# Kernel optimization log

Hardware: AMD Instinct MI355X
Metric: run time of the kernel (lower is better)

Reference implementation:

```python
"""Hybrid post-norm (DeepNorm) decoder layer with three parallel causal token mixers and learned gated merge.

Inputs:
  x         (BATCH, SEQ, D_MODEL)      residual stream
  mem       (BATCH, MEM_LEN, D_MODEL)  fixed memory tokens (shared by all layers)
  positions (BATCH, SEQ) int32         absolute positions for rotary
  weights   stacked with a leading DEPTH axis
Output:
  (BATCH, SEQ, D_MODEL)

Per layer:
  z = x @ W_in  (one combined projection, columns partitioned among all mixers + gates)
  A: differential attention (8 heads, two softmax maps each, partial rotary on first 1/4 of q/k dims)
  B: chunked causal spatial gating (gMLP SGU, chunks of 128, 8 channel groups, lower-triangular W_s)
  C: cross-attention into memory tokens (4 heads, no positional scheme)
  m = sum_b sigmoid(gate_b) * (branch_b @ W_b);  x = LN(alpha*x + m @ W_out)
  x = LN(alpha*x + SwiGLU(x))
"""
import math
import jax, jax.numpy as jnp
from jax import lax
import numpy as np

D_MODEL = 1024
BATCH = 4
SEQ = 8192
DEPTH = 1

DA_HEADS = 8
DA_HEAD_DIM = 64
DA_V_DIM = 2 * DA_HEAD_DIM
DA_QK_WIDTH = DA_HEADS * 2 * DA_HEAD_DIM
DA_V_WIDTH = DA_HEADS * DA_V_DIM
ROPE_THETA = 500000.0
ROT_DIM = DA_HEAD_DIM // 4
Q_BLOCK = 128
SG_GROUPS = 8
SG_CHUNK = 128
SG_WIDTH = 1024
SG_GROUP_DIM = SG_WIDTH // SG_GROUPS
MEM_LEN = 256
XA_HEADS = 4
XA_HEAD_DIM = 256
XA_WIDTH = XA_HEADS * XA_HEAD_DIM
N_BRANCHES = 3
D_FF = int(math.ceil(8 * D_MODEL / 3 / 256)) * 256
ALPHA = (2 * DEPTH) ** 0.25
BETA = (8 * DEPTH) ** -0.25
LN_EPS = 1e-5
RMS_EPS = 1e-5

SPLIT_SIZES = (DA_QK_WIDTH, DA_QK_WIDTH, DA_V_WIDTH, SG_WIDTH, SG_WIDTH, XA_WIDTH, N_BRANCHES * D_MODEL)
SPLIT_POINTS = [int(i) for i in np.cumsum(SPLIT_SIZES)[:-1]]
IN_WIDTH = int(sum(SPLIT_SIZES))


def layer_norm(x, g, b):
    xf = x.astype(jnp.float32)
    mu = jnp.mean(xf, axis=-1, keepdims=True)
    var = jnp.mean(jnp.square(xf - mu), axis=-1, keepdims=True)
    y = (xf - mu) * lax.rsqrt(var + LN_EPS) * g.astype(jnp.float32) + b.astype(jnp.float32)
    return y.astype(x.dtype)


def rms_norm(x, g):
    xf = x.astype(jnp.float32)
    y = xf * lax.rsqrt(jnp.mean(jnp.square(xf), axis=-1, keepdims=True) + RMS_EPS) * g.astype(jnp.float32)
    return y.astype(x.dtype)


def apply_partial_rope(t, cos, sin):
    half = ROT_DIM // 2
    t1 = t[..., :half].astype(jnp.float32)
    t2 = t[..., half:ROT_DIM].astype(jnp.float32)
    rot = jnp.concatenate([t1 * cos - t2 * sin, t2 * cos + t1 * sin], axis=-1).astype(t.dtype)
    return jnp.concatenate([rot, t[..., ROT_DIM:]], axis=-1)


def diff_attention(q, k, v, lam):
    B, H, _, S, dh = q.shape
    dv = v.shape[-1]
    nblk = S // Q_BLOCK
    scale = dh ** -0.5
    qb = q.reshape(B, H, 2, nblk, Q_BLOCK, dh).transpose(3, 0, 1, 2, 4, 5)
    kpos = jnp.arange(S)

    def one_block(args):
        qblk, start = args
        s = jnp.einsum('bhmqd,bhmkd->bhmqk', qblk, k).astype(jnp.float32) * scale
        qpos = start + jnp.arange(Q_BLOCK)
        causal = kpos[None, :] <= qpos[:, None]
        p = jax.nn.softmax(jnp.where(causal, s, -jnp.inf), axis=-1)
        w = p[:, :, 0] - lam * p[:, :, 1]
        return jnp.einsum('bhqk,bhkd->bhqd', w.astype(v.dtype), v)

    starts = jnp.arange(nblk) * Q_BLOCK
    out = lax.map(one_block, (qb, starts))
    return out.transpose(1, 2, 0, 3, 4).reshape(B, H, S, dv)


def spatial_gating(u, v, w_s, b_s, norm_g, norm_b):
    B, S, _ = u.shape
    nc = S // SG_CHUNK
    v = layer_norm(v, norm_g, norm_b)
    vc = v.reshape(B, nc, SG_CHUNK, SG_GROUPS, SG_GROUP_DIM)
    causal = jnp.tril(jnp.ones((SG_CHUNK, SG_CHUNK), dtype=bool))
    ws = jnp.where(causal[None], w_s, jnp.zeros_like(w_s))
    s = jnp.einsum('gts,bcsgd->bctgd', ws, vc) + b_s.T[None, None, :, :, None]
    return u * s.reshape(B, S, SG_WIDTH)


def memory_cross_attention(xq, mem_kv):
    B, S, _ = xq.shape
    M = mem_kv.shape[1]
    q = xq.reshape(B, S, XA_HEADS, XA_HEAD_DIM)
    k, v = jnp.split(mem_kv, 2, axis=-1)
    k = k.reshape(B, M, XA_HEADS, XA_HEAD_DIM)
    v = v.reshape(B, M, XA_HEADS, XA_HEAD_DIM)
    s = jnp.einsum('bshd,bmhd->bhsm', q, k).astype(jnp.float32) * (XA_HEAD_DIM ** -0.5)
    p = jax.nn.softmax(s, axis=-1).astype(v.dtype)
    return jnp.einsum('bhsm,bmhd->bshd', p, v).reshape(B, S, XA_WIDTH)


def setup_inputs(seed: int = 0) -> dict:
    key = jax.random.key(seed)
    ks = jax.random.split(key, 32)
    f32 = jnp.float32
    L, D = DEPTH, D_MODEL

    def nrm(k, shape, scale):
        return jax.random.normal(k, shape, f32) * scale

    x = nrm(ks[0], (BATCH, SEQ, D), 1.0)
    mem = nrm(ks[1], (BATCH, MEM_LEN, D), 1.0)
    offsets = jax.random.randint(ks[2], (BATCH, 1), 0, 1024, dtype=jnp.int32)
    positions = (jnp.arange(SEQ, dtype=jnp.int32)[None, :] + offsets).astype(jnp.int32)
    return {
        "x": x,
        "mem": mem,
        "positions": positions,
        "w_in": nrm(ks[3], (L, D, IN_WIDTH), D ** -0.5),
        "lambda_q1": nrm(ks[4], (L, DA_HEAD_DIM), 0.1),
        "lambda_k1": nrm(ks[5], (L, DA_HEAD_DIM), 0.1),
        "lambda_q2": nrm(ks[6], (L, DA_HEAD_DIM), 0.1),
        "lambda_k2": nrm(ks[7], (L, DA_HEAD_DIM), 0.1),
        "da_subln_g": 1.0 + nrm(ks[8], (L, DA_V_DIM), 0.02),
        "sg_norm_g": 1.0 + nrm(ks[9], (L, SG_WIDTH), 0.02),
        "sg_norm_b": nrm(ks[10], (L, SG_WIDTH), 0.02),
        "sg_w_s": nrm(ks[11], (L, SG_GROUPS, SG_CHUNK, SG_CHUNK), SG_CHUNK ** -0.5),
        "sg_b_s": 1.0 + nrm(ks[12], (L, SG_GROUPS, SG_CHUNK), 0.1),
        "w_mem_kv": nrm(ks[13], (L, D, 2 * XA_WIDTH), D ** -0.5),
        "w_br_attn": nrm(ks[14], (L, DA_V_WIDTH, D), DA_V_WIDTH ** -0.5),
        "w_br_sg": nrm(ks[15], (L, SG_WIDTH, D), SG_WIDTH ** -0.5),
        "w_br_mem": nrm(ks[16], (L, XA_WIDTH, D), XA_WIDTH ** -0.5),
        "w_out": nrm(ks[17], (L, D, D), BETA * D ** -0.5),
        "ln1_g": 1.0 + nrm(ks[18], (L, D), 0.02),
        "ln1_b": nrm(ks[19], (L, D), 0.02),
        "w_ffn_in": nrm(ks[20], (L, D, 2 * D_FF), D ** -0.5),
        "w_ffn_out": nrm(ks[21], (L, D_FF, D), BETA * D_FF ** -0.5),
        "ln2_g": 1.0 + nrm(ks[22], (L, D), 0.02),
        "ln2_b": nrm(ks[23], (L, D), 0.02),
    }


def reference(x, mem, positions, w_in, lambda_q1, lambda_k1, lambda_q2, lambda_k2, da_subln_g,
              sg_norm_g, sg_norm_b, sg_w_s, sg_b_s, w_mem_kv, w_br_attn, w_br_sg, w_br_mem, w_out,
              ln1_g, ln1_b, w_ffn_in, w_ffn_out, ln2_g, ln2_b):
    B, S, D = x.shape
    f32 = jnp.float32
    half = ROT_DIM // 2
    inv_freq = ROPE_THETA ** (-jnp.arange(half, dtype=f32) * 2.0 / ROT_DIM)
    ang = positions.astype(f32)[..., None] * inv_freq
    cos = jnp.cos(ang)[:, :, None, None, :]
    sin = jnp.sin(ang)[:, :, None, None, :]

    for l in range(DEPTH):
        lambda_init = 0.8 - 0.6 * math.exp(-0.3 * l)
        z = x @ w_in[l]
        q, k, v, su, sv, xq, gl = jnp.split(z, SPLIT_POINTS, axis=-1)

        q = apply_partial_rope(q.reshape(B, S, DA_HEADS, 2, DA_HEAD_DIM), cos, sin)
        k = apply_partial_rope(k.reshape(B, S, DA_HEADS, 2, DA_HEAD_DIM), cos, sin)
        q = q.transpose(0, 2, 3, 1, 4)
        k = k.transpose(0, 2, 3, 1, 4)
        va = v.reshape(B, S, DA_HEADS, DA_V_DIM).transpose(0, 2, 1, 3)
        lam = (jnp.exp(jnp.sum(lambda_q1[l].astype(f32) * lambda_k1[l].astype(f32)))
               - jnp.exp(jnp.sum(lambda_q2[l].astype(f32) * lambda_k2[l].astype(f32)))
               + lambda_init)
        o_da = diff_attention(q, k, va, lam)
        o_da = rms_norm(o_da, da_subln_g[l]) * (1.0 - lambda_init)
        o_da = o_da.transpose(0, 2, 1, 3).reshape(B, S, DA_V_WIDTH)

        o_sg = spatial_gating(jax.nn.gelu(su), jax.nn.gelu(sv), sg_w_s[l], sg_b_s[l],
                              sg_norm_g[l], sg_norm_b[l])

        o_xa = memory_cross_attention(xq, mem @ w_mem_kv[l])

        g = jax.nn.sigmoid(gl).reshape(B, S, N_BRANCHES, D)
        merged = (g[:, :, 0] * (o_da @ w_br_attn[l])
                  + g[:, :, 1] * (o_sg @ w_br_sg[l])
                  + g[:, :, 2] * (o_xa @ w_br_mem[l]))
        x = layer_norm(ALPHA * x + merged @ w_out[l], ln1_g[l], ln1_b[l])

        a, b = jnp.split(x @ w_ffn_in[l], 2, axis=-1)
        x = layer_norm(ALPHA * x + (jax.nn.silu(a) * b) @ w_ffn_out[l], ln2_g[l], ln2_b[l])
    return x
```

## Files before the change

kernel.hip:

```cpp
#include <hip/hip_runtime.h>
#include <hip/hip_cooperative_groups.h>
#include <cstdio>
#include <cstdint>
namespace cg = cooperative_groups;
namespace pg8 {
#define PG8_LAS __attribute__((address_space(3)))
typedef unsigned short bf16_t;
typedef short bf16x8 __attribute__((ext_vector_type(8)));
typedef float f32x4 __attribute__((ext_vector_type(4)));
typedef unsigned u32x4 __attribute__((ext_vector_type(4)));
constexpr int BM = 256, BK = 64, HALF = 128, HTB = HALF * BK * 2  , STAGE_BYTES = 8 * HTB, NXCD = 8, WGM = 8;

__host__ __device__ __forceinline__ int lds_byte(int r, int c) { const int st = (r >> 4) * 2 + (c >> 5), rr = r & 15, cc = c & 31, ob = rr * 64 + cc * 2; return st * 1024 + (ob ^ (((ob >> 9) & 1) << 5)); }
__host__ __device__ __forceinline__ void stage_rc(int b, int& R, int& C) { const int st = b / 1024, sb = b % 1024, swz = sb ^ (((sb >> 9) & 1) << 5); R = (st >> 1) * 16 + swz / 64; C = (st & 1) * 32 + (swz % 64) / 2; }
__host__ __device__ __forceinline__ int perm32(int rho) { const int n = rho >> 4, i = rho & 15; return 8 * (i >> 2) + 4 * n + (i & 3); }

struct Unit { int pm, pn; };
struct Gemm { const bf16_t* A; const bf16_t* Bt; int M, N, K; };

struct StaticOrder {
    int nM, nN, nwg, G, c;
    __host__ __device__ void init(int M, int N, int G_, int c_) { nM = M / BM; nN = N / BM; nwg = nM * nN; G = G_; c = c_; }
    __host__ __device__ bool next(int i, Unit& u) const {
        const long L = (long)i * G + c; if (L >= nwg) return false;
// ... 124 lines not shown
#undef PG8_WAIT_V
#undef PG8_WAIT_L
#undef PG8_BAR
#undef PG8_SCHED
}
}

constexpr int BATCH = 4, SEQ = 8192, DM = 1024, MTOK = BATCH * SEQ;
constexpr int MEMLEN = 256, DFF = 2816, NIN = 9216;
constexpr float ALPHA_RES = 1.189207115002721f;
constexpr float LOG2E = 1.4426950408889634f;
constexpr float QSCALE = 0.125f * LOG2E;
constexpr float XQSCALE = 0.0625f * LOG2E;
constexpr size_t MiB = 1u << 20, SLOT = 64 * MiB, SLOT_ELEMS = SLOT / 2;
constexpr size_t WS_WIN = 0, WS_WMKV = 18 * MiB, WS_WBR = 22 * MiB, WS_WOUT = 28 * MiB, WS_WFFI = 30 * MiB, WS_WFFO = 41 * MiB,
                 WS_MKV = 47 * MiB, WS_MEMB = 51 * MiB, WS_ROPE = 53 * MiB, WS_CTL = 56 * MiB, CTL_BYTES = 16384;
constexpr int LDS_BYTES = 147456, LDS_CTL_OFF = 147456 - 64;

typedef unsigned short bf16_t;
typedef short bf16x8 __attribute__((ext_vector_type(8)));
typedef short s16x4 __attribute__((ext_vector_type(4)));
typedef float f32x4 __attribute__((ext_vector_type(4)));
typedef float f32x16 __attribute__((ext_vector_type(16)));
typedef unsigned u32x4 __attribute__((ext_vector_type(4)));
typedef unsigned u32x2 __attribute__((ext_vector_type(2)));
#define LAS __attribute__((address_space(3)))
typedef LAS const char* lds_cptr;

__device__ __forceinline__ float bf2f(unsigned short b) { return __uint_as_float((unsigned)b << 16); }
__device__ __forceinline__ float bflo(unsigned w) { return __uint_as_float(w << 16); }
__device__ __forceinline__ float bfhi(unsigned w) { return __uint_as_float(w & 0xffff0000u); }
// ... 188 lines not shown
    return __uint_as_float(rr[0]) + __uint_as_float(rr[1]);
}
__device__ __forceinline__ void scale_rows(f32x16 (&o)[4], LAS float* wsf, float fac, int r32, int hi) {
    if (hi == 0) wsf[r32] = fac;
#pragma unroll
    for (int g = 0; g < 4; ++g) {
        const f32x4 a4 = *(LAS const f32x4*)(wsf + 8 * g + 4 * hi);
#pragma unroll
        for (int j = 0; j < 4; ++j)
#pragma unroll
            for (int db = 0; db < 4; ++db) o[db][4 * g + j] *= a4[j];
    }
}
#define SCHED_PIN() __builtin_amdgcn_sched_barrier(0)
__device__ __forceinline__ float max3f(float a, float b, float c) { return __builtin_fmaxf(__builtin_fmaxf(a, b), c); }
__device__ __forceinline__ void softmax_pv(f32x16& p0, f32x16& p1, f32x16& negm, float& l, f32x16 (&o)[4], LAS float* wsf, lds_cptr vp, bool first, int r32, int hi) {
    s16x4 va[8], vb[8];
#define RDV(buf, db) _Pragma("unroll") for (int ks = 0; ks < 4; ++ks) { buf[2 * ks] = vtr(vp + (db) * 4096 + ks * 1024); buf[2 * ks + 1] = vtr(vp + (db) * 4096 + ks * 1024 + 512); }
#define VF(buf, ks) ((bf16x8){buf[2 * (ks)][0], buf[2 * (ks)][1], buf[2 * (ks)][2], buf[2 * (ks)][3], buf[2 * (ks) + 1][0], buf[2 * (ks) + 1][1], buf[2 * (ks) + 1][2], buf[2 * (ks) + 1][3]})
#define PVM(buf, db) _Pragma("unroll") for (int ks = 0; ks < 4; ++ks) o[db] = __builtin_amdgcn_mfma_f32_32x32x16_bf16(__builtin_bit_cast(bf16x8, pw[ks]), VF(buf, ks), o[db], 0, 0, 0);
    RDV(va, 0)
    SCHED_PIN();
    float ra = max3f(p0[0], p0[1], p1[0]), rb = max3f(p0[2], p0[3], p1[1]);
    ra = max3f(ra, p1[2], p1[3]);
#pragma unroll
    for (int r = 4; r < 16; r += 4) { ra = max3f(ra, p0[r], p0[r + 1]); rb = max3f(rb, p0[r + 2], p0[r + 3]); ra = max3f(ra, p1[r], p1[r + 1]); rb = max3f(rb, p1[r + 2], p1[r + 3]); }
    const float rm = swapmax(__builtin_fmaxf(ra, rb));
    if (first) {
#pragma unroll
        for (int r = 0; r < 16; ++r) { p0[r] -= rm; p1[r] -= rm; negm[r] = -rm; }
    } else if (__any(rm > 8.0f)) {
        const float dl = __builtin_fmaxf(rm, 0.f);
#pragma unroll
        for (int r = 0; r < 16; ++r) { p0[r] -= dl; p1[r] -= dl; negm[r] -= dl; }
        const float alpha = fexp2(-dl);
        l *= alpha;
        scale_rows(o, wsf, alpha, r32, hi);
    }
    float s0 = 0.f, s1 = 0.f;
#pragma unroll
    for (int r = 0; r < 16; ++r) { p0[r] = fexp2(p0[r]); p1[r] = fexp2(p1[r]); s0 += p0[r]; s1 += p1[r]; }
    l += s0 + s1;
    u32x4 pw[4];
#pragma unroll
    for (int j = 0; j < 4; ++j) { pw[0][j] = pk(p0[2 * j], p0[2 * j + 1]); pw[1][j] = pk(p0[8 + 2 * j], p0[8 + 2 * j + 1]); pw[2][j] = pk(p1[2 * j], p1[2 * j + 1]); pw[3][j] = pk(p1[8 + 2 * j], p1[8 + 2 * j + 1]); }
    SCHED_PIN();
    RDV(vb, 1)
    SCHED_PIN();
    PVM(va, 0)
    SCHED_PIN();
    RDV(va, 2)
    SCHED_PIN();
    PVM(vb, 1)
    SCHED_PIN();
    RDV(vb, 3)
    SCHED_PIN();
    PVM(va, 2)
    SCHED_PIN();
    PVM(vb, 3)
#undef RDV
#undef VF
#undef PVM
}

constexpr int WSF_OFF = 139264;
constexpr int COMB_OFF = 65536, COMB_STRIDE = 136;

__device__ __forceinline__ void diff_unit(LAS unsigned char* l3, const bf16_t* Q, const bf16_t* K, const bf16_t* V, bf16_t* O, int b, int h, int qb, float lam, const float* subg) {
    int tid = threadIdx.x; asm volatile("" : "+v"(tid));
    const int lane = tid & 63, r32 = lane & 31, hi = lane >> 5;
    const int wid = __builtin_amdgcn_readfirstlane(tid >> 6), map = wid & 1, qblk = wid >> 1;
    const long rowbase = (long)b * SEQ; const int q0 = qb * 128;
    const int NT = (q0 + 128) / 64;
    LAS float* wsf = (LAS float*)(l3 + WSF_OFF) + wid * 32;
    const bf16_t* ksrc = K + (rowbase + lane) * 1024 + h * 128 + wid * 8;
    const bf16_t* vsrc = V + (rowbase + 16 * (wid & 3) + (lane >> 2)) * 1024 + h * 128 + (wid >> 2) * 32 + (lane & 3) * 8;
    const int kdst = wid * 1024 + lane * 16, vdst = 16384 + wid * 1024 + lane * 16;
    const bf16_t* Qw = Q + (rowbase + q0 + qblk * 32 + r32) * 1024 + h * 128 + map * 64;
    bf16x8 qr[4];
#pragma unroll
    for (int d0 = 0; d0 < 4; ++d0) qr[d0] = *(const bf16x8*)(Qw + d0 * 16 + hi * 8);
    const lds_cptr kp = (lds_cptr)l3 + map * 8192 + hi * 1024 + r32 * 16;
    const lds_cptr vp = (lds_cptr)l3 + 16384 + ((lane >> 4) & 1) * 32 + (lane & 3) * 8 + (4 * hi + ((lane & 15) >> 2)) * 64;
    float l = 0.f;
    f32x16 o[4], negm;
#pragma unroll
    for (int r = 0; r < 16; ++r) negm[r] = 0.f;
#pragma unroll
    for (int db = 0; db < 4; ++db)
#pragma unroll
        for (int r = 0; r < 16; ++r) o[db][r] = 0.f;
    u32x4 sk0, sk1, sv0, sv1;
    sk0 = *(const u32x4*)(ksrc); sk1 = *(const u32x4*)(ksrc + 64); sv0 = *(const u32x4*)(vsrc); sv1 = *(const u32x4*)(vsrc + 64);
    *(LAS u32x4*)(l3 + kdst) = sk0; *(LAS u32x4*)(l3 + kdst + 8192) = sk1; *(LAS u32x4*)(l3 + vdst) = sv0; *(LAS u32x4*)(l3 + vdst + 8192) = sv1;
    asm volatile("" :: "v"(qr[0]), "v"(qr[1]), "v"(qr[2]), "v"(qr[3]));
    __syncthreads();
    const int qlast = q0 + qblk * 32 + 31, qg = q0 + qblk * 32 + r32;
    for (int t = 0; t < NT; ++t) {
        const int cur = (t & 1) * 32768, nxt = 32768 - cur;
        const bool more = (t + 1 < NT);
        if (more) { const size_t adv = (size_t)(t + 1) * 64 * 1024;
            sk0 = *(const u32x4*)(ksrc + adv); sk1 = *(const u32x4*)(ksrc + adv + 64); sv0 = *(const u32x4*)(vsrc + adv); sv1 = *(const u32x4*)(vsrc + adv + 64); }
        if (t * 64 <= qlast) {
            f32x16 p0, p1;
            bf16x8 kf[8];
#pragma unroll
            for (int d0 = 0; d0 < 4; ++d0) { kf[2 * d0] = *(LAS const bf16x8*)(kp + cur + d0 * 2048); kf[2 * d0 + 1] = *(LAS const bf16x8*)(kp + cur + d0 * 2048 + 512); }
            SCHED_PIN();
            p0 = __builtin_amdgcn_mfma_f32_32x32x16_bf16(kf[0], qr[0], negm, 0, 0, 0);
            p1 = __builtin_amdgcn_mfma_f32_32x32x16_bf16(kf[1], qr[0], negm, 0, 0, 0);
#pragma unroll
            for (int d0 = 1; d0 < 4; ++d0) {
                p0 = __builtin_amdgcn_mfma_f32_32x32x16_bf16(kf[2 * d0], qr[d0], p0, 0, 0, 0);
                p1 = __builtin_amdgcn_mfma_f32_32x32x16_bf16(kf[2 * d0 + 1], qr[d0], p1, 0, 0, 0);
            }
            if (t >= NT - 2) {
                const int kb = t * 64 + 4 * hi;
#pragma unroll
                for (int r = 0; r < 16; ++r) { const int kv = kb + (r & 3) + 8 * (r >> 2); if (kv > qg) p0[r] = -INFINITY; if (kv + 32 > qg) p1[r] = -INFINITY; }
            }
            softmax_pv(p0, p1, negm, l, o, wsf, vp + cur, t == 0, r32, hi);
        }
        if (more) { *(LAS u32x4*)(l3 + nxt + kdst) = sk0; *(LAS u32x4*)(l3 + nxt + kdst + 8192) = sk1; *(LAS u32x4*)(l3 + nxt + vdst) = sv0; *(LAS u32x4*)(l3 + nxt + vdst + 8192) = sv1; }
        __syncthreads();
    }
    l = swapsum(l);
    scale_rows(o, wsf, 1.0f / l, r32, hi);
    LAS float* X = (LAS float*)(l3 + COMB_OFF) + qblk * (32 * COMB_STRIDE);
    if (map == 1) {
#pragma unroll
        for (int db = 0; db < 4; ++db)
#pragma unroll
            for (int r = 0; r < 16; ++r) X[crow(r, hi) * COMB_STRIDE + 32 * db + r32] = o[db][r];
    }
    __syncthreads();
    if (map == 0) {
#pragma unroll
        for (int db = 0; db < 4; ++db)
#pragma unroll
            for (int r = 0; r < 16; ++r) { const int idx = crow(r, hi) * COMB_STRIDE + 32 * db + r32; X[idx] = o[db][r] - lam * X[idx]; }
        const int q = lane >> 1, half = lane & 1;
        const LAS float* xr = X + q * COMB_STRIDE + half * 4;
// ... 52 lines not shown
        __syncthreads();
        f32x16 p0, p1;
#pragma unroll
        for (int dg = 0; dg < 4; ++dg) {
            bf16x8 qf[4], k0[4], k1[4];
#pragma unroll
            for (int j = 0; j < 4; ++j) { const int d0 = dg * 4 + j; qf[j] = *(LAS const bf16x8*)(qp + d0 * 4096); k0[j] = *(LAS const bf16x8*)(kp + d0 * 2048); k1[j] = *(LAS const bf16x8*)(kp + d0 * 2048 + 512); }
            SCHED_PIN();
#pragma unroll
            for (int j = 0; j < 4; ++j) {
                if (dg == 0 && j == 0) { p0 = __builtin_amdgcn_mfma_f32_32x32x16_bf16(k0[j], qf[j], negm, 0, 0, 0); p1 = __builtin_amdgcn_mfma_f32_32x32x16_bf16(k1[j], qf[j], negm, 0, 0, 0); }
                else { p0 = __builtin_amdgcn_mfma_f32_32x32x16_bf16(k0[j], qf[j], p0, 0, 0, 0); p1 = __builtin_amdgcn_mfma_f32_32x32x16_bf16(k1[j], qf[j], p1, 0, 0, 0); }
            }
            SCHED_PIN();
        }
        softmax_pv(p0, p1, negm, l, o, wsf, vp, t == 0, r32, hi);
        __syncthreads();
    }
    l = swapsum(l);
    scale_rows(o, wsf, 1.0f / l, r32, hi);
    int r32o = r32; asm volatile("" : "+v"(r32o));
    bf16_t* ob = O + (rowbase + q0 + qblk * 32) * 1024 + hh * 256 + half * 128 + r32o;
#pragma unroll
    for (int db = 0; db < 4; ++db)
#pragma unroll
        for (int r = 0; r < 16; ++r) ob[(size_t)crow(r, hi) * 1024 + 32 * db] = (bf16_t)(pk(o[db][r], 0.f) & 0xffffu);
}

constexpr int SG_V_OFF = 0, SG_ST_OFF = 32768;
__device__ __forceinline__ void sgu_unit(LAS unsigned char* l3, bf16_t* SU, const bf16_t* SV, int chunk, const float* Ws, const float* Bs, const float* gam, const float* bet) {
    int tid = threadIdx.x; asm volatile("" : "+v"(tid));
    const int lane = tid & 63, r32 = lane & 31, hi = lane >> 5;
    const int wid = __builtin_amdgcn_readfirstlane(tid >> 6);
    LAS float* st = (LAS float*)(l3 + SG_ST_OFF);
    const size_t R0 = (size_t)chunk * 128;
    for (int rr = 0; rr < 16; ++rr) {
        const int row = wid * 16 + rr;
        const bf16_t* p = SV + (R0 + row) * 1024 + lane * 8;
        const u32x4 a = *(const u32x4*)p, c = *(const u32x4*)(p + 512);
        float v[16] = {bflo(a.x), bfhi(a.x), bflo(a.y), bfhi(a.y), bflo(a.z), bfhi(a.z), bflo(a.w), bfhi(a.w), bflo(c.x), bfhi(c.x), bflo(c.y), bfhi(c.y), bflo(c.z), bfhi(c.z), bflo(c.w), bfhi(c.w)};
        float s = 0.f;
#pragma unroll
        for (int j = 0; j < 16; ++j) s += v[j];
        const float mean = wave_sum(s) * (1.0f / 1024.0f);
        float q = 0.f;
#pragma unroll
        for (int j = 0; j < 16; ++j) { const float d = v[j] - mean; q += d * d; }
        const float rstd = 1.0f / sqrtf(wave_sum(q) * (1.0f / 1024.0f) + 1e-5f);
        if (lane == 0) { st[row * 2] = mean; st[row * 2 + 1] = rstd; }
    }
    __syncthreads();
    const int tb = wid >> 1, dh = wid & 1;
    const lds_cptr vp = (lds_cptr)l3 + SG_V_OFF + ((lane >> 4) & 1) * 32 + (lane & 3) * 8 + (4 * hi + ((lane & 15) >> 2)) * 64;
    for (int g = 0; g < 8; ++g) {
        {
            const int s = tid >> 2, db = tid & 3;
            const float mean = st[s * 2], rstd = st[s * 2 + 1];
            const bf16_t* p = SV + (R0 + s) * 1024 + g * 128 + db * 32;
            const float* gp = gam + g * 128 + db * 32; const float* bp = bet + g * 128 + db * 32;
#pragma unroll
            for (int c = 0; c < 4; ++c) {
                const u32x4 a = *(const u32x4*)(p + c * 8);
                const f32x4 g0 = *(const f32x4*)(gp + c * 8), g1 = *(const f32x4*)(gp + c * 8 + 4), b0 = *(const f32x4*)(bp + c * 8), b1 = *(const f32x4*)(bp + c * 8 + 4);
                u32x4 w;
                w.x = pk((bflo(a.x) - mean) * rstd * g0[0] + b0[0], (bfhi(a.x) - mean) * rstd * g0[1] + b0[1]);
                w.y = pk((bflo(a.y) - mean) * rstd * g0[2] + b0[2], (bfhi(a.y) - mean) * rstd * g0[3] + b0[3]);
                w.z = pk((bflo(a.z) - mean) * rstd * g1[0] + b1[0], (bfhi(a.z) - mean) * rstd * g1[1] + b1[1]);
                w.w = pk((bflo(a.w) - mean) * rstd * g1[2] + b1[2], (bfhi(a.w) - mean) * rstd * g1[3] + b1[3]);
                *(LAS u32x4*)(l3 + SG_V_OFF + (db * 8 + (s >> 4)) * 1024 + (s & 15) * 64 + c * 16) = w;
            }
        }
        __syncthreads();
        f32x16 acc[2];
#pragma unroll
        for (int j = 0; j < 2; ++j)
#pragma unroll
            for (int r = 0; r < 16; ++r) acc[j][r] = 0.f;
        const int trow = 32 * tb + r32;
        const float* wrow = Ws + ((size_t)g * 128 + trow) * 128;
        const int nks = 2 * tb + 2;
        for (int ks = 0; ks < nks; ++ks) {
            const int s0 = 16 * ks + 4 * hi;
            f32x4 wa = *(const f32x4*)(wrow + s0), wb = *(const f32x4*)(wrow + s0 + 8);
#pragma unroll
            for (int j = 0; j < 4; ++j) { if (s0 + j > trow) wa[j] = 0.f; if (s0 + 8 + j > trow) wb[j] = 0.f; }
            u32x4 aw; aw.x = pk(wa[0], wa[1]); aw.y = pk(wa[2], wa[3]); aw.z = pk(wb[0], wb[1]); aw.w = pk(wb[2], wb[3]);
#pragma unroll
            for (int j = 0; j < 2; ++j) {
                const int db = 2 * dh + j;
                const s16x4 lo = vtr(vp + (db * 8 + ks) * 1024), hh = vtr(vp + (db * 8 + ks) * 1024 + 512);
                const bf16x8 vf = (bf16x8){lo[0], lo[1], lo[2], lo[3], hh[0], hh[1], hh[2], hh[3]};
                acc[j] = __builtin_amdgcn_mfma_f32_32x32x16_bf16(__builtin_bit_cast(bf16x8, aw), vf, acc[j], 0, 0, 0);
            }
        }
#pragma unroll
        for (int r = 0; r < 16; ++r) {
            const int tt = 32 * tb + crow(r, hi);
            const float bsv = Bs[g * 128 + tt];
            bf16_t* up = SU + (R0 + tt) * 1024 + g * 128 + 64 * dh + r32;
#pragma unroll
            for (int j = 0; j < 2; ++j) { const float uval = bf2f(up[32 * j]); up[32 * j] = (bf16_t)(pk(uval * (acc[j][r] + bsv), 0.f) & 0xffffu); }
        }
        __syncthreads();
    }
}

__device__ __forceinline__ unsigned pk2(float lo, float hi) { return pk(lo, hi); }
__device__ __forceinline__ void transpose_item(const float* W, int K, int N, bf16_t* WT, int k0, int n0, int out_row0, LAS float* scr, int lane) {
#pragma unroll 8
    for (int i = 0; i < 32; ++i) { const int kk = 2 * i + (lane >> 5); scr[kk * 33 + (lane & 31)] = W[(size_t)(k0 + kk) * N + n0 + (lane & 31)]; }
    asm volatile("s_waitcnt lgkmcnt(0)" ::: "memory");
    const int c = lane & 7;
#pragma unroll
    for (int j = 0; j < 4; ++j) { const int n = (lane >> 3) + 8 * j; const LAS float* s = scr + (8 * c) * 33 + n;
        u32x4 o; o.x = pk2(s[0 * 33], s[1 * 33]); o.y = pk2(s[2 * 33], s[3 * 33]); o.z = pk2(s[4 * 33], s[5 * 33]); o.w = pk2(s[6 * 33], s[7 * 33]);
        *(u32x4*)(WT + (size_t)(out_row0 + n) * K + k0 + 8 * c) = o; }
    asm volatile("s_waitcnt lgkmcnt(0)" ::: "memory");
}
__device__ __forceinline__ void row_to_bf16(const float* xrow, bf16_t* orow, int lane) {
// ... 109 lines not shown

#define KARG(k) karg_ptr(k)
__global__ void __launch_bounds__(512, 2) fwd_kernel(Args a) {
    extern __shared__ __attribute__((aligned(16))) unsigned char lds[];
    cg::grid_group grid = cg::this_grid();
    const int tid = threadIdx.x, lane = tid & 63, wave = __builtin_amdgcn_readfirstlane(tid >> 6);
    const int G = gridDim.x, bx = blockIdx.x;
    const int vcu = (G % 8 == 0) ? (bx % 8) * (G / 8) + bx / 8 : bx;
    LAS unsigned char* l3 = (LAS unsigned char*)lds;
    if (tid < 16) ((LAS unsigned*)(l3 + LDS_CTL_OFF))[tid] = 0u;
    __syncthreads();
    XcdBarrier xbar = xcd_barrier_post((unsigned*)((unsigned char*)KARG(25) + WS_CTL), (volatile LAS unsigned*)(l3 + LDS_CTL_OFF));
#define DECL_WS unsigned char* ws = (unsigned char*)KARG(25); float* out = (float*)KARG(24); (void)ws; (void)out; \
    bf16_t* WT_IN = (bf16_t*)(ws + WS_WIN); bf16_t* WT_MKV = (bf16_t*)(ws + WS_WMKV); bf16_t* WT_BR = (bf16_t*)(ws + WS_WBR); bf16_t* WT_OUT = (bf16_t*)(ws + WS_WOUT); \
    bf16_t* WT_FFI = (bf16_t*)(ws + WS_WFFI); bf16_t* WT_FFO = (bf16_t*)(ws + WS_WFFO); bf16_t* MKV = (bf16_t*)(ws + WS_MKV); bf16_t* MEMB = (bf16_t*)(ws + WS_MEMB); \
    float* ROPE = (float*)(ws + WS_ROPE); \
    bf16_t* XB = (bf16_t*)(ws + 1 * SLOT); bf16_t* QB = (bf16_t*)(ws + 2 * SLOT); bf16_t* KB = (bf16_t*)(ws + 3 * SLOT); bf16_t* VB = (bf16_t*)(ws + 4 * SLOT); \
    bf16_t* SUB = (bf16_t*)(ws + 5 * SLOT); bf16_t* SVB = (bf16_t*)(ws + 6 * SLOT); bf16_t* XQB = (bf16_t*)(ws + 7 * SLOT); \
    bf16_t* ODA = (bf16_t*)out; bf16_t* OXA = (bf16_t*)out + SLOT_ELEMS; \
    bf16_t* GB = QB; bf16_t* MGB = KB; bf16_t* X1B = VB; bf16_t* HB = SUB; \
    (void)WT_IN; (void)WT_MKV; (void)WT_BR; (void)WT_OUT; (void)WT_FFI; (void)WT_FFO; (void)MKV; (void)MEMB; (void)ROPE; (void)XB; (void)QB; (void)KB; (void)VB; (void)SUB; (void)SVB; (void)XQB; \
    (void)ODA; (void)OXA; (void)GB; (void)MGB; (void)X1B; (void)HB;
#if (PH_MASK >> 0) & 1
    {
        DECL_WS
        const float* x = (const float*)KARG(0); const float* mem = (const float*)KARG(1); const int* positions = (const int*)KARG(2); const float* w_in = (const float*)KARG(3);
        const float* w_mkv = (const float*)KARG(13); const float* w_br0 = (const float*)KARG(14); const float* w_br1 = (const float*)KARG(15); const float* w_br2 = (const float*)KARG(16);
        const float* w_out = (const float*)KARG(17); const float* w_ffi = (const float*)KARG(20); const float* w_ffo = (const float*)KARG(21);
        LAS float* scr = (LAS float*)(l3 + wave * 16384);
        const int gw = vcu * 8 + wave, NGW = G * 8;
        constexpr int I_IN = 16 * 288, I_MKV = 16 * 64, I_SQ = 16 * 32, I_FFI = 16 * 176, I_FFO = 44 * 32;
        constexpr int NITEMS = I_IN + I_MKV + 4 * I_SQ + I_FFI + I_FFO;
        for (int it = gw; it < NITEMS; it += NGW) {
            int r = it;
            if (r < I_IN) { const int nb = r % 288, kb = r / 288; transpose_item(w_in, 1024, NIN, WT_IN, kb * 64, nb * 32, nb * 32, scr, lane); continue; } r -= I_IN;
            if (r < I_MKV) { const int nb = r % 64, kb = r / 64; transpose_item(w_mkv, 1024, 2048, WT_MKV, kb * 64, nb * 32, nb * 32, scr, lane); continue; } r -= I_MKV;
            if (r < 3 * I_SQ) { const int w = r / I_SQ, rr = r % I_SQ, nb = rr % 32, kb = rr / 32; transpose_item(w == 0 ? w_br0 : (w == 1 ? w_br1 : w_br2), 1024, 1024, WT_BR + (size_t)w * 1024 * 1024, kb * 64, nb * 32, nb * 32, scr, lane); continue; } r -= 3 * I_SQ;
            if (r < I_SQ) { const int nb = r % 32, kb = r / 32; transpose_item(w_out, 1024, 1024, WT_OUT, kb * 64, nb * 32, nb * 32, scr, lane); continue; } r -= I_SQ;
            if (r < I_FFI) { const int nb = r % 176, kb = r / 176; const int n0 = nb * 32, hf = n0 / DFF, jn = n0 % DFF;
                transpose_item(w_ffi, 1024, 2 * DFF, WT_FFI, kb * 64, n0, 256 * (jn / 128) + 128 * hf + (jn % 128), scr, lane); continue; } r -= I_FFI;
            { const int nb = r % 32, kb = r / 32; transpose_item(w_ffo, DFF, 1024, WT_FFO, kb * 64, nb * 32, nb * 32, scr, lane); }
        }
        for (int m = gw; m < MTOK; m += NGW) row_to_bf16(x + (size_t)m * 1024, XB + (size_t)m * 1024, lane);
        for (int m = gw; m < BATCH * MEMLEN; m += NGW) row_to_bf16(mem + (size_t)m * 1024, MEMB + (size_t)m * 1024, lane);
        for (int idx = (vcu * 512 + tid); idx < MTOK * 8; idx += G * 512) {
            const int row = idx >> 3, i = idx & 7;
            const float invf = (i == 0) ? 1.0f : (i == 1) ? 0.1939227432012558f : (i == 2) ? 0.03760603070259094f : (i == 3) ? 0.007292664609849453f :
                               (i == 4) ? 0.0014142135623842478f : (i == 5) ? 0.00027424818836152554f : (i == 6) ? 5.3182957344688475e-05f : 1.0313385246263351e-05f;
            const float ang = (float)positions[row] * invf; float c, s; sincos_d(ang, c, s);
            ROPE[(size_t)row * 16 + i] = c; ROPE[(size_t)row * 16 + 8 + i] = s;
        }
    }
    grid.sync();
#endif
#if (PH_MASK >> 1) & 1
    {
        DECL_WS
        pg8::Gemm g{XB, WT_IN, MTOK, 6144, 1024}; pg8::StaticOrder S; S.init(MTOK, 6144, G, bx);
        pg8::EpiA E{QB, ROPE};
        pg8::gemm_phase<pg8::EpiA, pg8::StaticOrder, true, true>(l3, g, S, E);
        pg8::Gemm g2{MEMB, WT_MKV, BATCH * MEMLEN, 2048, 1024}; pg8::StaticOrder S2; S2.init(BATCH * MEMLEN, 2048, G, bx);
        pg8::EpiStore<0> E2{MKV, 2048};
        pg8::gemm_phase<pg8::EpiStore<0>, pg8::StaticOrder, true, true>(l3, g2, S2, E2);
    }
    xcd_barrier(xbar);
#endif
#if (PH_MASK >> 2) & 1
    {
        DECL_WS
        const float* lq1 = (const float*)KARG(4); const float* lk1 = (const float*)KARG(5); const float* lq2 = (const float*)KARG(6); const float* lk2 = (const float*)KARG(7);
        const float* subg = (const float*)KARG(8); const float* sg_g = (const float*)KARG(9); const float* sg_b = (const float*)KARG(10); const float* sg_ws = (const float*)KARG(11); const float* sg_bs = (const float*)KARG(12);
        float lam;
        { const float a1 = wave_sum(lq1[lane] * lk1[lane]), a2 = wave_sum(lq2[lane] * lk2[lane]); lam = expf(a1) - expf(a2) + 0.2f; }
#ifndef DIFF_REP
#define DIFF_REP 1
#endif
        for (int rep = 0; rep < DIFF_REP; ++rep)
        for (int i = 7; i >= 0; --i)
            for (int v = vcu; v < 256; v += G) {
                const int bh = v >> 3, s = v & 7, qb = 16 * (i >> 1) + ((i & 1) ? 15 - s : s);
                diff_unit(l3, QB, KB, VB, ODA, bh >> 3, bh & 7, qb, lam, subg);
            }
        for (int c = vcu; c < 256; c += G) sgu_unit(l3, SUB, SVB, c, sg_ws, sg_bs, sg_g, sg_b);
#ifndef CROSS_REP
#define CROSS_REP 1
#endif
        for (int rep = 0; rep < CROSS_REP; ++rep)
        for (int i = 0; i < 4; ++i)
            for (int v = vcu; v < 256; v += G) {
                const int c = v * 4 + i, bhh = c >> 6, qb = c & 63;
                cross_unit(l3, XQB, MKV, OXA, bhh >> 2, bhh & 3, qb);
                __syncthreads();
            }
    }
    xcd_barrier(xbar);
#endif
#if (PH_MASK >> 3) & 1
    {
// ... 78 lines not shown
```

Baseline: 3.104 ms.

## Software-pipeline diff-attention PV across waves; prepack SGU weights; batch SGU row stats

```diff
diff --git a/kernel.hip b/kernel.hip
--- a/kernel.hip
+++ b/kernel.hip
@@ -162,7 +162,7 @@
 constexpr float XQSCALE = 0.0625f * LOG2E;
 constexpr size_t MiB = 1u << 20, SLOT = 64 * MiB, SLOT_ELEMS = SLOT / 2;
 constexpr size_t WS_WIN = 0, WS_WMKV = 18 * MiB, WS_WBR = 22 * MiB, WS_WOUT = 28 * MiB, WS_WFFI = 30 * MiB, WS_WFFO = 41 * MiB,
-                 WS_MKV = 47 * MiB, WS_MEMB = 51 * MiB, WS_ROPE = 53 * MiB, WS_CTL = 56 * MiB, CTL_BYTES = 16384;
+                 WS_MKV = 47 * MiB, WS_MEMB = 51 * MiB, WS_ROPE = 53 * MiB, WS_CTL = 56 * MiB, CTL_BYTES = 16384, WS_WSF = 57 * MiB;
 constexpr int LDS_BYTES = 147456, LDS_CTL_OFF = 147456 - 64;
 
 typedef unsigned short bf16_t;
@@ -381,37 +381,37 @@
 }
 #define SCHED_PIN() __builtin_amdgcn_sched_barrier(0)
 __device__ __forceinline__ float max3f(float a, float b, float c) { return __builtin_fmaxf(__builtin_fmaxf(a, b), c); }
-__device__ __forceinline__ void softmax_pv(f32x16& p0, f32x16& p1, f32x16& negm, float& l, f32x16 (&o)[4], LAS float* wsf, lds_cptr vp, bool first, int r32, int hi) {
+__device__ __forceinline__ void softmax_part(f32x16& p0, f32x16& p1, f32x16& negm, float& l, f32x16 (&o)[4], u32x4 (&pw)[4], LAS float* wsf, bool first, int r32, int hi) {
+    float ra = max3f(p0[0], p0[1], p1[0]), rb = max3f(p0[2], p0[3], p1[1]);
+    ra = max3f(ra, p1[2], p1[3]);
+#pragma unroll
+    for (int r = 4; r < 16; r += 4) { ra = max3f(ra, p0[r], p0[r + 1]); rb = max3f(rb, p0[r + 2], p0[r + 3]); ra = max3f(ra, p1[r], p1[r + 1]); rb = max3f(rb, p1[r + 2], p1[r + 3]); }
+    const float rm = swapmax(__builtin_fmaxf(ra, rb));
+    if (first) {
+#pragma unroll
+        for (int r = 0; r < 16; ++r) { p0[r] -= rm; p1[r] -= rm; negm[r] = -rm; }
+    } else if (__any(rm > 8.0f)) {
+        const float dl = __builtin_fmaxf(rm, 0.f);
+#pragma unroll
+        for (int r = 0; r < 16; ++r) { p0[r] -= dl; p1[r] -= dl; negm[r] -= dl; }
+        const float alpha = fexp2(-dl);
+        l *= alpha;
+        scale_rows(o, wsf, alpha, r32, hi);
+    }
+    float s0 = 0.f, s1 = 0.f;
+#pragma unroll
+    for (int r = 0; r < 16; ++r) { p0[r] = fexp2(p0[r]); p1[r] = fexp2(p1[r]); s0 += p0[r]; s1 += p1[r]; }
+    l += s0 + s1;
+#pragma unroll
+    for (int j = 0; j < 4; ++j) { pw[0][j] = pk(p0[2 * j], p0[2 * j + 1]); pw[1][j] = pk(p0[8 + 2 * j], p0[8 + 2 * j + 1]); pw[2][j] = pk(p1[2 * j], p1[2 * j + 1]); pw[3][j] = pk(p1[8 + 2 * j], p1[8 + 2 * j + 1]); }
+}
+__device__ __forceinline__ void pv_part(const u32x4 (&pw)[4], f32x16 (&o)[4], lds_cptr vp) {
     s16x4 va[8], vb[8];
 #define RDV(buf, db) _Pragma("unroll") for (int ks = 0; ks < 4; ++ks) { buf[2 * ks] = vtr(vp + (db) * 4096 + ks * 1024); buf[2 * ks + 1] = vtr(vp + (db) * 4096 + ks * 1024 + 512); }
 #define VF(buf, ks) ((bf16x8){buf[2 * (ks)][0], buf[2 * (ks)][1], buf[2 * (ks)][2], buf[2 * (ks)][3], buf[2 * (ks) + 1][0], buf[2 * (ks) + 1][1], buf[2 * (ks) + 1][2], buf[2 * (ks) + 1][3]})
 #define PVM(buf, db) _Pragma("unroll") for (int ks = 0; ks < 4; ++ks) o[db] = __builtin_amdgcn_mfma_f32_32x32x16_bf16(__builtin_bit_cast(bf16x8, pw[ks]), VF(buf, ks), o[db], 0, 0, 0);
+    SCHED_PIN();
     RDV(va, 0)
-    SCHED_PIN();
-    float ra = max3f(p0[0], p0[1], p1[0]), rb = max3f(p0[2], p0[3], p1[1]);
-    ra = max3f(ra, p1[2], p1[3]);
-#pragma unroll
-    for (int r = 4; r < 16; r += 4) { ra = max3f(ra, p0[r], p0[r + 1]); rb = max3f(rb, p0[r + 2], p0[r + 3]); ra = max3f(ra, p1[r], p1[r + 1]); rb = max3f(rb, p1[r + 2], p1[r + 3]); }
-    const float rm = swapmax(__builtin_fmaxf(ra, rb));
-    if (first) {
-#pragma unroll
-        for (int r = 0; r < 16; ++r) { p0[r] -= rm; p1[r] -= rm; negm[r] = -rm; }
-    } else if (__any(rm > 8.0f)) {
-        const float dl = __builtin_fmaxf(rm, 0.f);
-#pragma unroll
-        for (int r = 0; r < 16; ++r) { p0[r] -= dl; p1[r] -= dl; negm[r] -= dl; }
-        const float alpha = fexp2(-dl);
-        l *= alpha;
-        scale_rows(o, wsf, alpha, r32, hi);
-    }
-    float s0 = 0.f, s1 = 0.f;
-#pragma unroll
-    for (int r = 0; r < 16; ++r) { p0[r] = fexp2(p0[r]); p1[r] = fexp2(p1[r]); s0 += p0[r]; s1 += p1[r]; }
-    l += s0 + s1;
-    u32x4 pw[4];
-#pragma unroll
-    for (int j = 0; j < 4; ++j) { pw[0][j] = pk(p0[2 * j], p0[2 * j + 1]); pw[1][j] = pk(p0[8 + 2 * j], p0[8 + 2 * j + 1]); pw[2][j] = pk(p1[2 * j], p1[2 * j + 1]); pw[3][j] = pk(p1[8 + 2 * j], p1[8 + 2 * j + 1]); }
-    SCHED_PIN();
     RDV(vb, 1)
     SCHED_PIN();
     PVM(va, 0)
@@ -425,30 +425,33 @@
     PVM(va, 2)
     SCHED_PIN();
     PVM(vb, 3)
+    SCHED_PIN();
 #undef RDV
 #undef VF
 #undef PVM
 }
 
 constexpr int WSF_OFF = 139264;
-constexpr int COMB_OFF = 65536, COMB_STRIDE = 136;
-
+constexpr int COMB_OFF = 0, COMB_STRIDE = 136;
+
+constexpr int DK_OFF = 0, DV_OFF = 32768;
 __device__ __forceinline__ void diff_unit(LAS unsigned char* l3, const bf16_t* Q, const bf16_t* K, const bf16_t* V, bf16_t* O, int b, int h, int qb, float lam, const float* subg) {
     int tid = threadIdx.x; asm volatile("" : "+v"(tid));
     const int lane = tid & 63, r32 = lane & 31, hi = lane >> 5;
     const int wid = __builtin_amdgcn_readfirstlane(tid >> 6), map = wid & 1, qblk = wid >> 1;
+    const bool late = wid >= 4;
     const long rowbase = (long)b * SEQ; const int q0 = qb * 128;
     const int NT = (q0 + 128) / 64;
     LAS float* wsf = (LAS float*)(l3 + WSF_OFF) + wid * 32;
     const bf16_t* ksrc = K + (rowbase + lane) * 1024 + h * 128 + wid * 8;
     const bf16_t* vsrc = V + (rowbase + 16 * (wid & 3) + (lane >> 2)) * 1024 + h * 128 + (wid >> 2) * 32 + (lane & 3) * 8;
-    const int kdst = wid * 1024 + lane * 16, vdst = 16384 + wid * 1024 + lane * 16;
+    const int kdst = DK_OFF + wid * 1024 + lane * 16, vdst = DV_OFF + wid * 1024 + lane * 16;
     const bf16_t* Qw = Q + (rowbase + q0 + qblk * 32 + r32) * 1024 + h * 128 + map * 64;
     bf16x8 qr[4];
 #pragma unroll
     for (int d0 = 0; d0 < 4; ++d0) qr[d0] = *(const bf16x8*)(Qw + d0 * 16 + hi * 8);
-    const lds_cptr kp = (lds_cptr)l3 + map * 8192 + hi * 1024 + r32 * 16;
-    const lds_cptr vp = (lds_cptr)l3 + 16384 + ((lane >> 4) & 1) * 32 + (lane & 3) * 8 + (4 * hi + ((lane & 15) >> 2)) * 64;
+    const lds_cptr kp = (lds_cptr)l3 + DK_OFF + map * 8192 + hi * 1024 + r32 * 16;
+    const lds_cptr vp = (lds_cptr)l3 + DV_OFF + ((lane >> 4) & 1) * 32 + (lane & 3) * 8 + (4 * hi + ((lane & 15) >> 2)) * 64;
     float l = 0.f;
     f32x16 o[4], negm;
 #pragma unroll
@@ -463,16 +466,20 @@
     asm volatile("" :: "v"(qr[0]), "v"(qr[1]), "v"(qr[2]), "v"(qr[3]));
     __syncthreads();
     const int qlast = q0 + qblk * 32 + 31, qg = q0 + qblk * 32 + r32;
+    u32x4 pw[4];
+    int vcur = 0;
     for (int t = 0; t < NT; ++t) {
-        const int cur = (t & 1) * 32768, nxt = 32768 - cur;
+        const int kcur = (t & 1) * 16384, knxt = 16384 - kcur;
+        const int vprev = (vcur == 0) ? 32768 : vcur - 16384, vnxt = (vcur == 32768) ? 0 : vcur + 16384;
         const bool more = (t + 1 < NT);
         if (more) { const size_t adv = (size_t)(t + 1) * 64 * 1024;
             sk0 = *(const u32x4*)(ksrc + adv); sk1 = *(const u32x4*)(ksrc + adv + 64); sv0 = *(const u32x4*)(vsrc + adv); sv1 = *(const u32x4*)(vsrc + adv + 64); }
+        if (late && t > 0) pv_part(pw, o, vp + vprev);
         if (t * 64 <= qlast) {
             f32x16 p0, p1;
             bf16x8 kf[8];
 #pragma unroll
-            for (int d0 = 0; d0 < 4; ++d0) { kf[2 * d0] = *(LAS const bf16x8*)(kp + cur + d0 * 2048); kf[2 * d0 + 1] = *(LAS const bf16x8*)(kp + cur + d0 * 2048 + 512); }
+            for (int d0 = 0; d0 < 4; ++d0) { kf[2 * d0] = *(LAS const bf16x8*)(kp + kcur + d0 * 2048); kf[2 * d0 + 1] = *(LAS const bf16x8*)(kp + kcur + d0 * 2048 + 512); }
             SCHED_PIN();
             p0 = __builtin_amdgcn_mfma_f32_32x32x16_bf16(kf[0], qr[0], negm, 0, 0, 0);
             p1 = __builtin_amdgcn_mfma_f32_32x32x16_bf16(kf[1], qr[0], negm, 0, 0, 0);
@@ -486,13 +493,17 @@
 #pragma unroll
                 for (int r = 0; r < 16; ++r) { const int kv = kb + (r & 3) + 8 * (r >> 2); if (kv > qg) p0[r] = -INFINITY; if (kv + 32 > qg) p1[r] = -INFINITY; }
             }
-            softmax_pv(p0, p1, negm, l, o, wsf, vp + cur, t == 0, r32, hi);
-        }
-        if (more) { *(LAS u32x4*)(l3 + nxt + kdst) = sk0; *(LAS u32x4*)(l3 + nxt + kdst + 8192) = sk1; *(LAS u32x4*)(l3 + nxt + vdst) = sv0; *(LAS u32x4*)(l3 + nxt + vdst + 8192) = sv1; }
+            softmax_part(p0, p1, negm, l, o, pw, wsf, t == 0, r32, hi);
+            if (!late) pv_part(pw, o, vp + vcur);
+        }
+        if (more) { *(LAS u32x4*)(l3 + knxt + kdst) = sk0; *(LAS u32x4*)(l3 + knxt + kdst + 8192) = sk1; *(LAS u32x4*)(l3 + vnxt + vdst) = sv0; *(LAS u32x4*)(l3 + vnxt + vdst + 8192) = sv1; }
         __syncthreads();
-    }
+        vcur = vnxt;
+    }
+    if (late) { const int vlast = (vcur == 0) ? 32768 : vcur - 16384; pv_part(pw, o, vp + vlast); }
     l = swapsum(l);
     scale_rows(o, wsf, 1.0f / l, r32, hi);
+    __syncthreads();
     LAS float* X = (LAS float*)(l3 + COMB_OFF) + qblk * (32 * COMB_STRIDE);
     if (map == 1) {
 #pragma unroll
@@ -575,7 +586,7 @@
             }
             SCHED_PIN();
         }
-        softmax_pv(p0, p1, negm, l, o, wsf, vp, t == 0, r32, hi);
+        { u32x4 pw[4]; softmax_part(p0, p1, negm, l, o, pw, wsf, t == 0, r32, hi); pv_part(pw, o, vp); }
         __syncthreads();
     }
     l = swapsum(l);
@@ -588,34 +599,58 @@
         for (int r = 0; r < 16; ++r) ob[(size_t)crow(r, hi) * 1024 + 32 * db] = (bf16_t)(pk(o[db][r], 0.f) & 0xffffu);
 }
 
-constexpr int SG_V_OFF = 0, SG_ST_OFF = 32768;
-__device__ __forceinline__ void sgu_unit(LAS unsigned char* l3, bf16_t* SU, const bf16_t* SV, int chunk, const float* Ws, const float* Bs, const float* gam, const float* bet) {
+constexpr int SG_V_OFF = 0, SG_ST_OFF = 32768, SG_S_OFF = 40960, SG_S_STRIDE = 144;
+__device__ __forceinline__ void sgu_unit(LAS unsigned char* l3, bf16_t* SU, const bf16_t* SV, int chunk, const bf16_t* WsF, const float* Bs, const float* gam, const float* bet) {
     int tid = threadIdx.x; asm volatile("" : "+v"(tid));
     const int lane = tid & 63, r32 = lane & 31, hi = lane >> 5;
     const int wid = __builtin_amdgcn_readfirstlane(tid >> 6);
     LAS float* st = (LAS float*)(l3 + SG_ST_OFF);
+    LAS float* Sx = (LAS float*)(l3 + SG_S_OFF);
     const size_t R0 = (size_t)chunk * 128;
-    for (int rr = 0; rr < 16; ++rr) {
-        const int row = wid * 16 + rr;
-        const bf16_t* p = SV + (R0 + row) * 1024 + lane * 8;
-        const u32x4 a = *(const u32x4*)p, c = *(const u32x4*)(p + 512);
-        float v[16] = {bflo(a.x), bfhi(a.x), bflo(a.y), bfhi(a.y), bflo(a.z), bfhi(a.z), bflo(a.w), bfhi(a.w), bflo(c.x), bfhi(c.x), bflo(c.y), bfhi(c.y), bflo(c.z), bfhi(c.z), bflo(c.w), bfhi(c.w)};
-        float s = 0.f;
-#pragma unroll
-        for (int j = 0; j < 16; ++j) s += v[j];
-        const float mean = wave_sum(s) * (1.0f / 1024.0f);
-        float q = 0.f;
-#pragma unroll
-        for (int j = 0; j < 16; ++j) { const float d = v[j] - mean; q += d * d; }
-        const float rstd = 1.0f / sqrtf(wave_sum(q) * (1.0f / 1024.0f) + 1e-5f);
-        if (lane == 0) { st[row * 2] = mean; st[row * 2 + 1] = rstd; }
+#pragma unroll 1
+    for (int rq = 0; rq < 4; ++rq) {
+        u32x4 a[4], c[4];
+#pragma unroll
+        for (int j = 0; j < 4; ++j) { const bf16_t* p = SV + (R0 + wid * 16 + rq * 4 + j) * 1024 + lane * 8; a[j] = *(const u32x4*)p; c[j] = *(const u32x4*)(p + 512); }
+        float s[4], q[4];
+#pragma unroll
+        for (int j = 0; j < 4; ++j) {
+            s[j] = ((bflo(a[j].x) + bfhi(a[j].x)) + (bflo(a[j].y) + bfhi(a[j].y))) + ((bflo(a[j].z) + bfhi(a[j].z)) + (bflo(a[j].w) + bfhi(a[j].w)))
+                 + ((bflo(c[j].x) + bfhi(c[j].x)) + (bflo(c[j].y) + bfhi(c[j].y))) + ((bflo(c[j].z) + bfhi(c[j].z)) + (bflo(c[j].w) + bfhi(c[j].w)));
+        }
+#pragma unroll
+        for (int o = 1; o < 64; o <<= 1) {
+#pragma unroll
+            for (int j = 0; j < 4; ++j) s[j] += __shfl_xor(s[j], o);
+        }
+#pragma unroll
+        for (int j = 0; j < 4; ++j) {
+            const float mean = s[j] * (1.0f / 1024.0f); s[j] = mean;
+            float d, qq = 0.f;
+            d = bflo(a[j].x) - mean; qq += d * d; d = bfhi(a[j].x) - mean; qq += d * d; d = bflo(a[j].y) - mean; qq += d * d; d = bfhi(a[j].y) - mean; qq += d * d;
+            d = bflo(a[j].z) - mean; qq += d * d; d = bfhi(a[j].z) - mean; qq += d * d; d = bflo(a[j].w) - mean; qq += d * d; d = bfhi(a[j].w) - mean; qq += d * d;
+            d = bflo(c[j].x) - mean; qq += d * d; d = bfhi(c[j].x) - mean; qq += d * d; d = bflo(c[j].y) - mean; qq += d * d; d = bfhi(c[j].y) - mean; qq += d * d;
+            d = bflo(c[j].z) - mean; qq += d * d; d = bfhi(c[j].z) - mean; qq += d * d; d = bflo(c[j].w) - mean; qq += d * d; d = bfhi(c[j].w) - mean; qq += d * d;
+            q[j] = qq;
+        }
+#pragma unroll
+        for (int o = 1; o < 64; o <<= 1) {
+#pragma unroll
+            for (int j = 0; j < 4; ++j) q[j] += __shfl_xor(q[j], o);
+        }
+        if (lane == 0) {
+#pragma unroll
+            for (int j = 0; j < 4; ++j) { const int row = wid * 16 + rq * 4 + j; st[row * 2] = s[j]; st[row * 2 + 1] = 1.0f / sqrtf(q[j] * (1.0f / 1024.0f) + 1e-5f); }
+        }
     }
     __syncthreads();
     const int tb = wid >> 1, dh = wid & 1;
     const lds_cptr vp = (lds_cptr)l3 + SG_V_OFF + ((lane >> 4) & 1) * 32 + (lane & 3) * 8 + (4 * hi + ((lane & 15) >> 2)) * 64;
+    const int srow = tid >> 2, sc = tid & 3;
+#pragma unroll 1
     for (int g = 0; g < 8; ++g) {
         {
-            const int s = tid >> 2, db = tid & 3;
+            const int s = srow, db = sc;
             const float mean = st[s * 2], rstd = st[s * 2 + 1];
             const bf16_t* p = SV + (R0 + s) * 1024 + g * 128 + db * 32;
             const float* gp = gam + g * 128 + db * 32; const float* bp = bet + g * 128 + db * 32;
@@ -631,39 +666,47 @@
                 *(LAS u32x4*)(l3 + SG_V_OFF + (db * 8 + (s >> 4)) * 1024 + (s & 15) * 64 + c * 16) = w;
             }
         }
+        u32x4 uu[4];
+        bf16_t* up = SU + (R0 + srow) * 1024 + g * 128 + sc * 8;
+#pragma unroll
+        for (int i = 0; i < 4; ++i) uu[i] = *(const u32x4*)(up + 32 * i);
         __syncthreads();
         f32x16 acc[2];
 #pragma unroll
         for (int j = 0; j < 2; ++j)
 #pragma unroll
             for (int r = 0; r < 16; ++r) acc[j][r] = 0.f;
-        const int trow = 32 * tb + r32;
-        const float* wrow = Ws + ((size_t)g * 128 + trow) * 128;
+        const bf16_t* wf = WsF + ((size_t)(g * 4 + tb) * 8) * 512 + lane * 8;
         const int nks = 2 * tb + 2;
         for (int ks = 0; ks < nks; ++ks) {
-            const int s0 = 16 * ks + 4 * hi;
-            f32x4 wa = *(const f32x4*)(wrow + s0), wb = *(const f32x4*)(wrow + s0 + 8);
-#pragma unroll
-            for (int j = 0; j < 4; ++j) { if (s0 + j > trow) wa[j] = 0.f; if (s0 + 8 + j > trow) wb[j] = 0.f; }
-            u32x4 aw; aw.x = pk(wa[0], wa[1]); aw.y = pk(wa[2], wa[3]); aw.z = pk(wb[0], wb[1]); aw.w = pk(wb[2], wb[3]);
+            const bf16x8 aw = *(const bf16x8*)(wf + ks * 512);
 #pragma unroll
             for (int j = 0; j < 2; ++j) {
                 const int db = 2 * dh + j;
                 const s16x4 lo = vtr(vp + (db * 8 + ks) * 1024), hh = vtr(vp + (db * 8 + ks) * 1024 + 512);
                 const bf16x8 vf = (bf16x8){lo[0], lo[1], lo[2], lo[3], hh[0], hh[1], hh[2], hh[3]};
-                acc[j] = __builtin_amdgcn_mfma_f32_32x32x16_bf16(__builtin_bit_cast(bf16x8, aw), vf, acc[j], 0, 0, 0);
+                acc[j] = __builtin_amdgcn_mfma_f32_32x32x16_bf16(aw, vf, acc[j], 0, 0, 0);
             }
         }
 #pragma unroll
         for (int r = 0; r < 16; ++r) {
             const int tt = 32 * tb + crow(r, hi);
             const float bsv = Bs[g * 128 + tt];
-            bf16_t* up = SU + (R0 + tt) * 1024 + g * 128 + 64 * dh + r32;
-#pragma unroll
-            for (int j = 0; j < 2; ++j) { const float uval = bf2f(up[32 * j]); up[32 * j] = (bf16_t)(pk(uval * (acc[j][r] + bsv), 0.f) & 0xffffu); }
+#pragma unroll
+            for (int j = 0; j < 2; ++j) Sx[tt * SG_S_STRIDE + 64 * dh + 32 * j + r32] = acc[j][r] + bsv;
         }
         __syncthreads();
-    }
+#pragma unroll
+        for (int i = 0; i < 4; ++i) {
+            const LAS float* sp = Sx + srow * SG_S_STRIDE + (sc + 4 * i) * 8;
+            const f32x4 s0 = *(LAS const f32x4*)sp, s1 = *(LAS const f32x4*)(sp + 4);
+            u32x4 w;
+            w.x = pk(bflo(uu[i].x) * s0[0], bfhi(uu[i].x) * s0[1]); w.y = pk(bflo(uu[i].y) * s0[2], bfhi(uu[i].y) * s0[3]);
+            w.z = pk(bflo(uu[i].z) * s1[0], bfhi(uu[i].z) * s1[1]); w.w = pk(bflo(uu[i].w) * s1[2], bfhi(uu[i].w) * s1[3]);
+            *(u32x4*)(up + 32 * i) = w;
+        }
+    }
+    __syncthreads();
 }
 
 __device__ __forceinline__ unsigned pk2(float lo, float hi) { return pk(lo, hi); }
@@ -803,7 +846,7 @@
 #define DECL_WS unsigned char* ws = (unsigned char*)KARG(25); float* out = (float*)KARG(24); (void)ws; (void)out; \
     bf16_t* WT_IN = (bf16_t*)(ws + WS_WIN); bf16_t* WT_MKV = (bf16_t*)(ws + WS_WMKV); bf16_t* WT_BR = (bf16_t*)(ws + WS_WBR); bf16_t* WT_OUT = (bf16_t*)(ws + WS_WOUT); \
     bf16_t* WT_FFI = (bf16_t*)(ws + WS_WFFI); bf16_t* WT_FFO = (bf16_t*)(ws + WS_WFFO); bf16_t* MKV = (bf16_t*)(ws + WS_MKV); bf16_t* MEMB = (bf16_t*)(ws + WS_MEMB); \
-    float* ROPE = (float*)(ws + WS_ROPE); \
+    float* ROPE = (float*)(ws + WS_ROPE); bf16_t* WSF = (bf16_t*)(ws + WS_WSF); (void)WSF; \
     bf16_t* XB = (bf16_t*)(ws + 1 * SLOT); bf16_t* QB = (bf16_t*)(ws + 2 * SLOT); bf16_t* KB = (bf16_t*)(ws + 3 * SLOT); bf16_t* VB = (bf16_t*)(ws + 4 * SLOT); \
     bf16_t* SUB = (bf16_t*)(ws + 5 * SLOT); bf16_t* SVB = (bf16_t*)(ws + 6 * SLOT); bf16_t* XQB = (bf16_t*)(ws + 7 * SLOT); \
     bf16_t* ODA = (bf16_t*)out; bf16_t* OXA = (bf16_t*)out + SLOT_ELEMS; \
@@ -832,6 +875,19 @@
         }
         for (int m = gw; m < MTOK; m += NGW) row_to_bf16(x + (size_t)m * 1024, XB + (size_t)m * 1024, lane);
         for (int m = gw; m < BATCH * MEMLEN; m += NGW) row_to_bf16(mem + (size_t)m * 1024, MEMB + (size_t)m * 1024, lane);
+        {
+            const float* sg_ws = (const float*)KARG(11);
+            for (int idx = vcu * 512 + tid; idx < 8 * 4 * 8 * 64; idx += G * 512) {
+                const int ln = idx & 63, ks = (idx >> 6) & 7, tbb = (idx >> 9) & 3, gg = idx >> 11;
+                const int trow = 32 * tbb + (ln & 31), s0 = 16 * ks + 4 * (ln >> 5);
+                const float* wrow = sg_ws + ((size_t)gg * 128 + trow) * 128;
+                f32x4 wa = *(const f32x4*)(wrow + s0), wb = *(const f32x4*)(wrow + s0 + 8);
+#pragma unroll
+                for (int j = 0; j < 4; ++j) { if (s0 + j > trow) wa[j] = 0.f; if (s0 + 8 + j > trow) wb[j] = 0.f; }
+                u32x4 aw; aw.x = pk(wa[0], wa[1]); aw.y = pk(wa[2], wa[3]); aw.z = pk(wb[0], wb[1]); aw.w = pk(wb[2], wb[3]);
+                *(u32x4*)(WSF + (size_t)idx * 8) = aw;
+            }
+        }
         for (int idx = (vcu * 512 + tid); idx < MTOK * 8; idx += G * 512) {
             const int row = idx >> 3, i = idx & 7;
             const float invf = (i == 0) ? 1.0f : (i == 1) ? 0.1939227432012558f : (i == 2) ? 0.03760603070259094f : (i == 3) ? 0.007292664609849453f :
@@ -858,7 +914,7 @@
     {
         DECL_WS
         const float* lq1 = (const float*)KARG(4); const float* lk1 = (const float*)KARG(5); const float* lq2 = (const float*)KARG(6); const float* lk2 = (const float*)KARG(7);
-        const float* subg = (const float*)KARG(8); const float* sg_g = (const float*)KARG(9); const float* sg_b = (const float*)KARG(10); const float* sg_ws = (const float*)KARG(11); const float* sg_bs = (const float*)KARG(12);
+        const float* subg = (const float*)KARG(8); const float* sg_g = (const float*)KARG(9); const float* sg_b = (const float*)KARG(10); const float* sg_bs = (const float*)KARG(12);
         float lam;
         { const float a1 = wave_sum(lq1[lane] * lk1[lane]), a2 = wave_sum(lq2[lane] * lk2[lane]); lam = expf(a1) - expf(a2) + 0.2f; }
 #ifndef DIFF_REP
@@ -870,7 +926,7 @@
                 const int bh = v >> 3, s = v & 7, qb = 16 * (i >> 1) + ((i & 1) ? 15 - s : s);
                 diff_unit(l3, QB, KB, VB, ODA, bh >> 3, bh & 7, qb, lam, subg);
             }
-        for (int c = vcu; c < 256; c += G) sgu_unit(l3, SUB, SVB, c, sg_ws, sg_bs, sg_g, sg_b);
+        for (int c = vcu; c < 256; c += G) sgu_unit(l3, SUB, SVB, c, WSF, sg_bs, sg_g, sg_b);
 #ifndef CROSS_REP
 #define CROSS_REP 1
 #endif
```

After: 3.003 ms. 1.03x faster.
